# Performance work log

Measured on AMD Instinct MI355X. Metric: run time of the kernel, lower is better.

The kernel has to match this reference:

```python
import math
import jax, jax.numpy as jnp
from jax import lax
import numpy as np

D_MODEL = 1024
BATCH = 16
SEQ = 256
DEPTH = 1
DEC_BATCH = 4
DEC_SEQ = 2048

GRID_W = 64
MIX_WIDTH = D_MODEL
RET_WIDTH = MIX_WIDTH // 2
RET_HEADS = 4
RET_DK = RET_WIDTH // RET_HEADS
RET_DV = RET_DK
S5_WIDTH = MIX_WIDTH - RET_WIDTH
S5_CH = 16
S5_GROUPS = S5_WIDTH // S5_CH
S5_STATE = 64
D_FF = 4 * D_MODEL
CTX_CHUNK = 64
N_DIR = 2
ALPHA = (2 * DEPTH) ** 0.25
BETA = (8 * DEPTH) ** -0.25
LN_EPS = 1e-5
IN_COLS = 4 * RET_WIDTH + S5_WIDTH


def _norm(x):
    xf = x.astype(jnp.float32)
    mu = jnp.mean(xf, axis=-1, keepdims=True)
    var = jnp.mean(jnp.square(xf - mu), axis=-1, keepdims=True)
    return ((xf - mu) * lax.rsqrt(var + LN_EPS)).astype(x.dtype)


def _ln_affine(x, g, b):
    return (_norm(x).astype(jnp.float32) * g.astype(jnp.float32) + b.astype(jnp.float32)).astype(x.dtype)


def _retention_forward(q, k, v, log_gamma, s0, chunk, n_chunks):
    b, h, _, dk = q.shape
    dv = v.shape[-1]
    qc = q.reshape(b, h, n_chunks, chunk, dk)
    kc = k.reshape(b, h, n_chunks, chunk, dk)
    vc = v.reshape(b, h, n_chunks, chunk, dv)
    pos = jnp.arange(chunk, dtype=jnp.float32)
    lg = log_gamma[:, None]
    rel = pos[:, None] - pos[None, :]
    decay_mat = jnp.where(rel[None] >= 0, jnp.exp(lg[..., None] * jnp.maximum(rel, 0.0)[None]), 0.0)
    scores = jnp.einsum('bhnid,bhnjd->bhnij', qc, kc) * decay_mat[None, :, None]
    o_intra = jnp.einsum('bhnij,bhnje->bhnie', scores, vc)
    k_dec = kc * jnp.exp(lg * (chunk - 1 - pos))[None, :, None, :, None]
    kv = jnp.einsum('bhnjd,bhnje->nbhde', k_dec, vc)
    chunk_decay = jnp.exp(log_gamma * chunk)[None, :, None, None]

    def step(s, kv_n):
        return chunk_decay * s + kv_n, s

    s_final, s_prev = lax.scan(step, s0, kv)
    o_inter = jnp.einsum('bhnid,nbhde->bhnie', qc, s_prev) * jnp.exp(lg * (pos + 1.0))[None, :, None, :, None]
    o = (o_intra + o_inter).reshape(b, h, n_chunks * chunk, dv)
    return o, s_final


def _bidir_retention(q, k, v, log_gamma2, s0_2, chunk, n_chunks):
    flip = lambda t: jnp.flip(t, axis=2)
    o_f, s_f = _retention_forward(q, k, v, log_gamma2[0], s0_2[:, 0], chunk, n_chunks)
    o_b, s_b = _retention_forward(flip(q), flip(k), flip(v), log_gamma2[1], s0_2[:, 1], chunk, n_chunks)
    return o_f + flip(o_b), jnp.stack([s_f, s_b], axis=1)


def _lin_combine(e1, e2):
    a1, x1 = e1
    a2, x2 = e2
    return a1 * a2, a2 * x1 + x2


def _s5_scan(u_c, a_re, a_im, log_dt, b_mat, s0):
    l = u_c.shape[1]
    a = lax.complex(a_re, a_im)
    a_dt = a * jnp.exp(log_dt)[:, None]
    a_bar = jnp.exp(a_dt)
    b_bar = ((a_bar - 1.0) / a)[..., None] * b_mat
    bu = jnp.einsum('gpc,blgc->blgp', b_bar, u_c)
    a_all = jnp.broadcast_to(a_bar, bu.shape)
    _, s = lax.associative_scan(_lin_combine, (a_all, bu), axis=1)
    steps = jnp.arange(1, l + 1, dtype=jnp.float32)[:, None, None]
    s = s + jnp.exp(steps * a_dt[None])[None] * s0[:, None]
    return s, s[:, -1]


def _bidir_s5(u, a_re2, a_im2, log_dt2, b_re, b_im, c_re, c_im, d_skip, s0_re2, s0_im2):
    f32 = lambda t: t.astype(jnp.float32)
    u_c = u.astype(jnp.complex64)
    b_mat = lax.complex(f32(b_re), f32(b_im))
    c_mat = lax.complex(f32(c_re), f32(c_im))
    s0 = lax.complex(f32(s0_re2), f32(s0_im2))
    s_f, fin_f = _s5_scan(u_c, f32(a_re2[0]), f32(a_im2[0]), f32(log_dt2[0]), b_mat, s0[:, 0])
    s_b, fin_b = _s5_scan(jnp.flip(u_c, axis=1), f32(a_re2[1]), f32(a_im2[1]), f32(log_dt2[1]), b_mat, s0[:, 1])
    s = s_f + jnp.flip(s_b, axis=1)
    y = jnp.real(jnp.einsum('gcp,blgp->blgc', c_mat, s)) + f32(d_skip).reshape(S5_GROUPS, S5_CH) * u
    fin = jnp.stack([fin_f, fin_b], axis=1)
    return y, jnp.real(fin), jnp.imag(fin)


def _trunk_layer(x, cond, ret_s0, s5_s0_re, s5_s0_im, chunk, n_chunks,
                 w_ada, b_ada, w_in, ret_decay, s5_a_re, s5_a_im, s5_log_dt,
                 s5_b_re, s5_b_im, s5_c_re, s5_c_im, s5_d, w_glu, b_glu, w_out,
                 ln1_g, ln1_b, w_ff1, b_ff1, w_ff2, b_ff2, ln2_g, ln2_b):
    bsz, l, _ = x.shape
    mod = jax.nn.silu(cond) @ w_ada + b_ada
    sh1, sc1, g1, sh2, sc2, g2 = jnp.split(mod[:, None, :], 6, axis=-1)
    h = _norm(x) * (1.0 + sc1) + sh1
    proj = h @ w_in
    q, k, v, g, u = jnp.split(proj, [RET_WIDTH, 2 * RET_WIDTH, 3 * RET_WIDTH, 4 * RET_WIDTH], axis=-1)
    heads = lambda t: t.reshape(bsz, l, RET_HEADS, RET_DK).transpose(0, 2, 1, 3).astype(jnp.float32)
    o_ret, ret_state = _bidir_retention(heads(q), heads(k) * (RET_DK ** -0.5), heads(v),
                                        jax.nn.log_sigmoid(ret_decay.astype(jnp.float32)),
                                        ret_s0.astype(jnp.float32), chunk, n_chunks)
    o_ret = _norm(o_ret).transpose(0, 2, 1, 3).reshape(bsz, l, RET_WIDTH)
    o_ret = o_ret * jax.nn.silu(g.astype(jnp.float32))
    y, s5_re, s5_im = _bidir_s5(u.reshape(bsz, l, S5_GROUPS, S5_CH).astype(jnp.float32),
                                s5_a_re, s5_a_im, s5_log_dt, s5_b_re, s5_b_im, s5_c_re, s5_c_im,
                                s5_d, s5_s0_re, s5_s0_im)
    y = jax.nn.gelu(y.reshape(bsz, l, S5_WIDTH))
    y = y * jax.nn.sigmoid(y @ w_glu.astype(jnp.float32) + b_glu.astype(jnp.float32))
    mix = jnp.concatenate([o_ret, y], axis=-1).astype(x.dtype) @ w_out
    x = _ln_affine(ALPHA * x + g1 * mix, ln1_g, ln1_b)
    h = _norm(x) * (1.0 + sc2) + sh2
    f = jnp.square(jax.nn.relu(h @ w_ff1 + b_ff1)) @ w_ff2 + b_ff2
    x = _ln_affine(ALPHA * x + g2 * f, ln2_g, ln2_b)
    return x, ret_state, s5_re, s5_im


def setup_inputs(seed: int = 0) -> dict:
    key = jax.random.key(seed)
    ks = jax.random.split(key, 40)
    nrm = lambda i, shape, s: s * jax.random.normal(ks[i], shape, jnp.float32)
    ret_init = jnp.asarray(np.log(2.0 ** (5 + np.arange(RET_HEADS)) - 1.0), jnp.float32)
    a_im_init = jnp.asarray(np.pi * np.arange(S5_STATE), jnp.float32)
    inp = {}
    inp["x_prompt"] = nrm(0, (BATCH, SEQ, D_MODEL), 1.0)
    inp["x_sample"] = nrm(1, (DEC_BATCH, DEC_SEQ, D_MODEL), 1.0)
    inp["state_ret"] = nrm(2, (DEC_BATCH, DEPTH, N_DIR, RET_HEADS, RET_DK, RET_DV), 1.0)
    inp["state_s5_re"] = nrm(3, (DEC_BATCH, DEPTH, N_DIR, S5_GROUPS, S5_STATE), 0.1)
    inp["state_s5_im"] = nrm(4, (DEC_BATCH, DEPTH, N_DIR, S5_GROUPS, S5_STATE), 0.1)
    inp["c"] = nrm(5, (DEC_BATCH, D_MODEL), 1.0)
    inp["c_ctx"] = nrm(6, (D_MODEL,), 1.0)
    inp["w_ada"] = nrm(7, (DEPTH, D_MODEL, 6 * D_MODEL), 0.5 * D_MODEL ** -0.5)
    inp["b_ada"] = nrm(8, (DEPTH, 6 * D_MODEL), 0.02)
    inp["w_in"] = nrm(9, (DEPTH, D_MODEL, IN_COLS), D_MODEL ** -0.5)
    inp["ret_decay"] = ret_init + nrm(10, (DEPTH, N_DIR, RET_HEADS), 0.05)
    inp["s5_a_re"] = -0.5 + nrm(11, (DEPTH, N_DIR, S5_GROUPS, S5_STATE), 0.01)
    inp["s5_a_im"] = a_im_init + nrm(12, (DEPTH, N_DIR, S5_GROUPS, S5_STATE), 0.01)
    inp["s5_log_dt"] = jax.random.uniform(ks[13], (DEPTH, N_DIR, S5_GROUPS), jnp.float32, math.log(1e-3), math.log(1e-1))
    inp["s5_b_re"] = nrm(14, (DEPTH, S5_GROUPS, S5_STATE, S5_CH), (2.0 * S5_CH) ** -0.5)
    inp["s5_b_im"] = nrm(15, (DEPTH, S5_GROUPS, S5_STATE, S5_CH), (2.0 * S5_CH) ** -0.5)
    inp["s5_c_re"] = nrm(16, (DEPTH, S5_GROUPS, S5_CH, S5_STATE), (2.0 * S5_STATE) ** -0.5)
    inp["s5_c_im"] = nrm(17, (DEPTH, S5_GROUPS, S5_CH, S5_STATE), (2.0 * S5_STATE) ** -0.5)
    inp["s5_d"] = nrm(18, (DEPTH, S5_WIDTH), 1.0)
    inp["w_glu"] = nrm(19, (DEPTH, S5_WIDTH, S5_WIDTH), S5_WIDTH ** -0.5)
    inp["b_glu"] = nrm(20, (DEPTH, S5_WIDTH), 0.02)
    inp["w_out"] = nrm(21, (DEPTH, MIX_WIDTH, D_MODEL), BETA * MIX_WIDTH ** -0.5)
    inp["ln1_g"] = 1.0 + nrm(22, (DEPTH, D_MODEL), 0.02)
    inp["ln1_b"] = nrm(23, (DEPTH, D_MODEL), 0.02)
    inp["w_ff1"] = nrm(24, (DEPTH, D_MODEL, D_FF), D_MODEL ** -0.5)
    inp["b_ff1"] = nrm(25, (DEPTH, D_FF), 0.02)
    inp["w_ff2"] = nrm(26, (DEPTH, D_FF, D_MODEL), BETA * D_FF ** -0.5)
    inp["b_ff2"] = nrm(27, (DEPTH, D_MODEL), 0.02)
    inp["ln2_g"] = 1.0 + nrm(28, (DEPTH, D_MODEL), 0.02)
    inp["ln2_b"] = nrm(29, (DEPTH, D_MODEL), 0.02)
    return inp


def reference(x_prompt, x_sample, state_ret, state_s5_re, state_s5_im, c, c_ctx,
              w_ada, b_ada, w_in, ret_decay, s5_a_re, s5_a_im, s5_log_dt,
              s5_b_re, s5_b_im, s5_c_re, s5_c_im, s5_d, w_glu, b_glu, w_out,
              ln1_g, ln1_b, w_ff1, b_ff1, w_ff2, b_ff2, ln2_g, ln2_b):
    n_ctx_chunks = x_prompt.shape[1] // CTX_CHUNK
    rows = x_sample.shape[1] // GRID_W
    bp = x_prompt.shape[0]
    zeros_ret = jnp.zeros((bp, N_DIR, RET_HEADS, RET_DK, RET_DV), jnp.float32)
    zeros_s5 = jnp.zeros((bp, N_DIR, S5_GROUPS, S5_STATE), jnp.float32)
    y_p, y_s = x_prompt, x_sample
    rets, s5rs, s5is = [], [], []
    for layer in range(DEPTH):
        params = (w_ada[layer], b_ada[layer], w_in[layer], ret_decay[layer], s5_a_re[layer], s5_a_im[layer],
                  s5_log_dt[layer], s5_b_re[layer], s5_b_im[layer], s5_c_re[layer], s5_c_im[layer], s5_d[layer],
                  w_glu[layer], b_glu[layer], w_out[layer], ln1_g[layer], ln1_b[layer], w_ff1[layer], b_ff1[layer],
                  w_ff2[layer], b_ff2[layer], ln2_g[layer], ln2_b[layer])
        y_p, r_st, s5_re, s5_im = _trunk_layer(y_p, c_ctx[None, :], zeros_ret, zeros_s5, zeros_s5,
                                               CTX_CHUNK, n_ctx_chunks, *params)
        rets.append(r_st)
        s5rs.append(s5_re)
        s5is.append(s5_im)
        y_s, _, _, _ = _trunk_layer(y_s, c, state_ret[:, layer], state_s5_re[:, layer], state_s5_im[:, layer],
                                    GRID_W, rows, *params)
    new_state_ret = jnp.stack(rets, axis=1)
    new_state_s5_re = jnp.stack(s5rs, axis=1)
    new_state_s5_im = jnp.stack(s5is, axis=1)
    return (y_p, y_s, new_state_ret, new_state_s5_re, new_state_s5_im)
```

## Files before the change

kernel.hip:

```cpp
#include <hip/hip_runtime.h>
#include <cstdio>
#include <cstdint>
namespace pg8 {
#define PG8_LAS __attribute__((address_space(3)))
typedef unsigned short bf16_t;
typedef short bf16x8 __attribute__((ext_vector_type(8)));
typedef float f32x4 __attribute__((ext_vector_type(4)));
typedef unsigned u32x4 __attribute__((ext_vector_type(4)));
constexpr int BM = 256, BK = 64, HALF = 128, HTB = HALF * BK * 2  , STAGE_BYTES = 8 * HTB, NXCD = 8, WGM = 8;

__host__ __device__ __forceinline__ int lds_byte(int r, int c) { const int st = (r >> 4) * 2 + (c >> 5), rr = r & 15, cc = c & 31, ob = rr * 64 + cc * 2; return st * 1024 + (ob ^ (((ob >> 9) & 1) << 5)); }
__host__ __device__ __forceinline__ void stage_rc(int b, int& R, int& C) { const int st = b / 1024, sb = b % 1024, swz = sb ^ (((sb >> 9) & 1) << 5); R = (st >> 1) * 16 + swz / 64; C = (st & 1) * 32 + (swz % 64) / 2; }
__host__ __device__ __forceinline__ int perm32(int rho) { const int n = rho >> 4, i = rho & 15; return 8 * (i >> 2) + 4 * n + (i & 3); }

struct Unit { int pm, pn; };
struct Gemm { const bf16_t* A; const bf16_t* Bt; int M, N, K; };

struct StaticOrder {
    int nM, nN, nwg, G, c;
    __host__ __device__ void init(int M, int N, int G_, int c_) { nM = M / BM; nN = N / BM; nwg = nM * nN; G = G_; c = c_; }
    __host__ __device__ bool next(int i, Unit& u) const {
        const long L = (long)i * G + c; if (L >= nwg) return false;
        int wgid = (int)L; { const int q = nwg / NXCD, r = nwg % NXCD, xcd = wgid % NXCD, off = wgid / NXCD; wgid = (xcd < r ? xcd * (q + 1) : r * (q + 1) + (xcd - r) * q) + off; }
        const int nig = WGM * nN, gid = wgid / nig, fm = gid * WGM, gsz = (nM - fm) < WGM ? (nM - fm) : WGM;
// ... 9 lines not shown
    const f32x2 av = __builtin_elementwise_abs(v), d = av * 0.2316418882f + 1.0f;
    f32x2 t; t.x = __builtin_amdgcn_rcpf(d.x); t.y = __builtin_amdgcn_rcpf(d.y);
    f32x2 q = t * 0.5307027145f + (-0.7265760135f); q = q * t + 0.7107068705f; q = q * t + (-0.142248368f); q = q * t + 0.127414796f; q = q * t;
    const f32x2 s = (v * v) * (-0.72134752044f);
    f32x2 e; e.x = __builtin_amdgcn_exp2f(s.x); e.y = __builtin_amdgcn_exp2f(s.y);
    const f32x2 m = v * (q * e), r = v - m;
    f32x2 o; o.x = v.x < 0.f ? m.x : r.x; o.y = v.y < 0.f ? m.y : r.y; return o;
}

template <int ACT  > struct EpiBf16 {
    static constexpr bool PERM = true, AFTER_DRAIN = false; static_assert(ACT == 0 || ACT == 1, "EpiBf16: ACT is 0 (none) or 1 (gelu_pk)");
    bf16_t* O; int ldc; const float* bias; int split_cols; size_t split_stride; float scale0;
    __device__ __forceinline__ void operator()(const f32x4 (&acc)[2][2][4][2], const Unit& u, int wr, int wc, int fr, int fq) const {
        const int row0 = u.pm * BM + wr * 64 + fr; int colt = u.pn * BM; bf16_t* base = O;
        float sc = 1.f; if (split_cols) { const int t = colt / split_cols; base += (size_t)t * split_stride; colt -= t * split_cols; if (t == 0) sc = scale0; }
        const int col0 = colt + wc * 32 + 8 * fq, bcol0 = u.pn * BM + wc * 32 + 8 * fq;
        f32x4 bv[2][2];
#pragma unroll
        for (int bj = 0; bj < 2; ++bj)
#pragma unroll
            for (int n = 0; n < 2; ++n) bv[bj][n] = bias ? *(const f32x4*)(bias + bcol0 + bj * HALF + 4 * n) : (f32x4){0.f, 0.f, 0.f, 0.f};
#pragma unroll
        for (int ai = 0; ai < 2; ++ai)
#pragma unroll
            for (int m = 0; m < 4; ++m) { bf16_t* rowp = base + (size_t)(row0 + ai * HALF + m * 16) * ldc + col0;
#pragma unroll
                for (int bj = 0; bj < 2; ++bj) { f32x4 v0 = acc[ai][bj][m][0] + bv[bj][0], v1 = acc[ai][bj][m][1] + bv[bj][1];
                    if (ACT == 1) { f32x2 a = gelu_pk((f32x2){v0[0], v0[1]}), b = gelu_pk((f32x2){v0[2], v0[3]}), c = gelu_pk((f32x2){v1[0], v1[1]}), d = gelu_pk((f32x2){v1[2], v1[3]});
                        v0 = (f32x4){a.x, a.y, b.x, b.y}; v1 = (f32x4){c.x, c.y, d.x, d.y}; }
                    v0 = v0 * sc; v1 = v1 * sc; u32x4 w; w.x = cvt_pk_bf16(v0[0], v0[1]); w.y = cvt_pk_bf16(v0[2], v0[3]); w.z = cvt_pk_bf16(v1[0], v1[1]); w.w = cvt_pk_bf16(v1[2], v1[3]);
                    *(u32x4*)(rowp + bj * HALF) = w; } }
    }
};
struct EpiSqRelu {
    static constexpr bool PERM = true, AFTER_DRAIN = false;
    bf16_t* O; int ldc; const float* bias;
    __device__ __forceinline__ void operator()(const f32x4 (&acc)[2][2][4][2], const Unit& u, int wr, int wc, int fr, int fq) const {
        const int row0 = u.pm * BM + wr * 64 + fr; const int col0 = u.pn * BM + wc * 32 + 8 * fq;
        f32x4 bv[2][2];
#pragma unroll
        for (int bj = 0; bj < 2; ++bj)
#pragma unroll
            for (int n = 0; n < 2; ++n) bv[bj][n] = *(const f32x4*)(bias + col0 + bj * HALF + 4 * n);
#pragma unroll
        for (int ai = 0; ai < 2; ++ai)
#pragma unroll
            for (int m = 0; m < 4; ++m) { bf16_t* rowp = O + (size_t)(row0 + ai * HALF + m * 16) * ldc + col0;
#pragma unroll
                for (int bj = 0; bj < 2; ++bj) { f32x4 v0 = acc[ai][bj][m][0] + bv[bj][0], v1 = acc[ai][bj][m][1] + bv[bj][1];
#pragma unroll
                    for (int e = 0; e < 4; ++e) { const float a = fmaxf(v0[e], 0.f), b = fmaxf(v1[e], 0.f); v0[e] = a * a; v1[e] = b * b; }
                    u32x4 w; w.x = cvt_pk_bf16(v0[0], v0[1]); w.y = cvt_pk_bf16(v0[2], v0[3]); w.z = cvt_pk_bf16(v1[0], v1[1]); w.w = cvt_pk_bf16(v1[2], v1[3]);
                    *(u32x4*)(rowp + bj * HALF) = w; } }
    }
};
struct EpiGlu {
    static constexpr bool PERM = true, AFTER_DRAIN = false;
    const bf16_t* Y; int ldy; bf16_t* O; int ldo; int ocol0; const float* bias;
    __device__ __forceinline__ void operator()(const f32x4 (&acc)[2][2][4][2], const Unit& u, int wr, int wc, int fr, int fq) const {
        const int row0 = u.pm * BM + wr * 64 + fr; const int col0 = u.pn * BM + wc * 32 + 8 * fq;
        f32x4 bv[2][2];
#pragma unroll
        for (int bj = 0; bj < 2; ++bj)
#pragma unroll
            for (int n = 0; n < 2; ++n) bv[bj][n] = *(const f32x4*)(bias + col0 + bj * HALF + 4 * n);
#pragma unroll
// ... 156 lines not shown
#undef PG8_SCHED
}
}
#ifndef PG8_SP2
#define PG8_SP2 true
#endif
#ifndef PG8_ALIGN
#define PG8_ALIGN true
#endif
constexpr int NWAVES = 8;
constexpr int D = 1024, NTOK = 12288, NCTX = 4096, INC = 2560, FF = 4096, SW = 512;
constexpr int N_RET_UNITS = 192;
constexpr int N_S5_ITEMS = 192;
constexpr float LN_EPS = 1e-5f;
constexpr float ALPHA = 1.18920711500272f;
constexpr float KSCALE = 0.08838834764831845f;
constexpr float LOG2E = 1.4426950408889634f;

constexpr size_t MiB = 1u << 20;
constexpr size_t WS_CTL = 0, CTL_ZERO_BYTES = 64 * 1024;
constexpr size_t WS_MOD = 1 * MiB;
constexpr size_t WS_ABAR = 2 * MiB, WS_AT = WS_ABAR + 64 * 1024, WS_BTAB = WS_ABAR + 128 * 1024, WS_CTAB = WS_ABAR + 512 * 1024;
constexpr size_t WS_WIN = 4 * MiB, WS_WGLU = 9 * MiB, WS_WOUT = 10 * MiB, WS_WFF1 = 12 * MiB, WS_WFF2 = 20 * MiB;
constexpr size_t WS_H = 28 * MiB;
constexpr size_t WS_X1 = 52 * MiB;
constexpr size_t WS_PROJ = 100 * MiB;
constexpr size_t WS_KV = 160 * MiB;
constexpr size_t WS_E = 176 * MiB;
constexpr size_t WS_MIX = 184 * MiB;
constexpr size_t WS_YG = 208 * MiB;
constexpr size_t WS_FFH = 100 * MiB;
constexpr size_t WS_TZY = 220 * MiB;
constexpr size_t WS_WE = 228 * MiB;
constexpr size_t WS_END = 232 * MiB;
constexpr int CW_BAR = 4096;

constexpr int RING_BYTES = 131072, S5_LDS_BYTES = 2 * 128 * 528, LDSCTL_OFF = S5_LDS_BYTES, MISC_OFF = LDSCTL_OFF + 320, LDS_BYTES = 147456;
static_assert(S5_LDS_BYTES >= RING_BYTES && MISC_OFF + 128 <= LDS_BYTES, "LDS map");

#define GAS __attribute__((address_space(1)))
#define LAS __attribute__((address_space(3)))
typedef unsigned short bf16;
typedef unsigned v4u __attribute__((ext_vector_type(4)));
typedef float f32x4 __attribute__((ext_vector_type(4)));
typedef float f32x2 __attribute__((ext_vector_type(2)));
typedef short bf16x8 __attribute__((ext_vector_type(8)));
#define LDS_WAIT() asm volatile("s_waitcnt lgkmcnt(0)" ::: "memory")
typedef __bf16 bf16x2_t __attribute__((ext_vector_type(2)));
__device__ __forceinline__ unsigned pk2(float lo, float hi) { unsigned r; asm("v_cvt_pk_bf16_f32 %0, %1, %2" : "=v"(r) : "v"(lo), "v"(hi)); return r; }
__device__ __forceinline__ unsigned f2bf(float f) { return pk2(f, f) & 0xffffu; }
__device__ __forceinline__ unsigned pk2c(float lo, float hi) { const f32x2 v = {lo, hi}; const bf16x2_t b = __builtin_convertvector(v, bf16x2_t); return __builtin_bit_cast(unsigned, b); }
__device__ __forceinline__ float bf2f(unsigned short b) { return __uint_as_float((unsigned)b << 16); }
__device__ __forceinline__ float bflo(unsigned w) { return __uint_as_float(w << 16); }
__device__ __forceinline__ float bfhi(unsigned w) { return __uint_as_float(w & 0xffff0000u); }

#define XB_TMO      128
#define XB_XCNT(j)  (256  + 64 * (j))
#define XB_XSUB(j)  (1280 + 64 * (j))
#define XB_XGEN(j)  (2304 + 64 * (j))
#define XB_TOP      3328
#define XB_TOPGEN   3392
#define XCD_BAR_WORDS 3456
#define XB_SPIN_CAP (1u << 18)
__device__ __forceinline__ unsigned xb_ld(unsigned* p)              { return __hip_atomic_load(p, __ATOMIC_RELAXED, __HIP_MEMORY_SCOPE_AGENT); }
__device__ __forceinline__ unsigned xb_add(unsigned* p, unsigned v) { return __hip_atomic_fetch_add(p, v, __ATOMIC_RELAXED, __HIP_MEMORY_SCOPE_AGENT); }
__device__ __forceinline__ unsigned xb_xcc_id() { return (unsigned)__builtin_amdgcn_s_getreg((3 << 11) | 20) & 0xFu; }
#define XB_SPIN(cond, bar) do { unsigned _sp = 0; while (cond) { __builtin_amdgcn_s_sleep(1); \
// ... 183 lines not shown
__device__ __forceinline__ void row_load(const float* xrow, int lane, f32x4 (&v)[4]) {
    const GAS f32x4* xr = (const GAS f32x4*)xrow + lane;
#pragma unroll
    for (int j = 0; j < 4; ++j) v[j] = xr[64 * j];
}
__device__ __forceinline__ void row_norm(f32x4 (&v)[4]) {
    float s = 0.f;
#pragma unroll
    for (int j = 0; j < 4; ++j) s += (v[j].x + v[j].y) + (v[j].z + v[j].w);
    const float mean = wave_sum(s) * (1.f / D); float s2 = 0.f;
#pragma unroll
    for (int j = 0; j < 4; ++j) { v[j] = v[j] - mean; s2 += (v[j].x * v[j].x + v[j].y * v[j].y) + (v[j].z * v[j].z + v[j].w * v[j].w); }
    const float rstd = 1.f / sqrtf(wave_sum(s2) * (1.f / D) + LN_EPS);
#pragma unroll
    for (int j = 0; j < 4; ++j) v[j] = v[j] * rstd;
}
__device__ __forceinline__ void row_mod_store(const f32x4 (&v)[4], const float* sh, const float* scl, bf16* orow, int lane) {
    GAS unsigned long long* o8 = (GAS unsigned long long*)orow + lane;
#pragma unroll
    for (int j = 0; j < 4; ++j) { const f32x4 a = *((const GAS f32x4*)sh + lane + 64 * j), b = *((const GAS f32x4*)scl + lane + 64 * j);
        const f32x4 r = v[j] * (b + 1.f) + a;
        o8[64 * j] = (unsigned long long)pk2(r.x, r.y) | ((unsigned long long)pk2(r.z, r.w) << 32); }
}
__device__ __forceinline__ int cond_of_row(int m) { return m < NCTX ? 0 : 1 + ((m - NCTX) >> 11); }

struct RetUnit { int b, h, sc, row0, lu; bool ctx; };
__device__ __forceinline__ RetUnit ret_unit(int u) {
    RetUnit r; r.ctx = u < 64;
    if (r.ctx) { r.b = u >> 2; r.h = u & 3; r.sc = 0; r.row0 = r.b * 256; r.lu = 0; }
    else { const int lu = u - 64; r.lu = lu; r.b = lu >> 5; r.h = (lu >> 3) & 3; r.sc = lu & 7; r.row0 = NCTX + r.b * 2048 + r.sc * 256; }
    return r;
}
#define MFMA16(a, b, c) __builtin_amdgcn_mfma_f32_16x16x32_bf16((a), (b), (c), 0, 0, 0)

__device__ __forceinline__ void ret_states_unit(LAS unsigned char* lds, int u, int tid, const bf16* proj, const float* ret_decay, bf16* kvws, float* out_state) {
    const int lane = tid & 63, w = __builtin_amdgcn_readfirstlane(tid >> 6), fr = lane & 15, fq = lane >> 4;
    const RetUnit U = ret_unit(u);
    const float lgf = log2_sigmoid(ret_decay[U.h]), lgb = log2_sigmoid(ret_decay[4 + U.h]);
    LAS bf16* Vt = (LAS bf16*)lds; LAS bf16* Kft = (LAS bf16*)(lds + 18432); LAS bf16* Kbt = (LAS bf16*)(lds + 36864);
    f32x4 acc[2][8];
#pragma unroll
    for (int a = 0; a < 2; ++a)
#pragma unroll
        for (int c = 0; c < 8; ++c) acc[a][c] = (f32x4){0.f, 0.f, 0.f, 0.f};
    const int dir = w >> 2, dkb = (w & 3) * 32;
    v4u kreg[2], vreg[2];
#define R1_LOAD(sl) do { _Pragma("unroll") for (int i = 0; i < 2; ++i) { const int idx = tid + 512 * i, tt = idx & 63, ch = idx >> 6; \
        const bf16* rp = proj + (size_t)(U.row0 + 64 * (sl) + tt) * INC + U.h * 128 + ch * 8; kreg[i] = *(const GAS v4u*)(rp + 512); vreg[i] = *(const GAS v4u*)(rp + 1024); } } while (0)
    R1_LOAD(0);
    for (int sl = 0; sl < 4; ++sl) {
        __syncthreads();
#pragma unroll
        for (int i = 0; i < 2; ++i) { const int idx = tid + 512 * i, tt = idx & 63, ch = idx >> 6, tl = 64 * sl + tt;
            const float wf = __builtin_amdgcn_exp2f((float)(255 - tl) * lgf), wb = __builtin_amdgcn_exp2f((float)tl * lgb);
            const unsigned kw[4] = {kreg[i].x, kreg[i].y, kreg[i].z, kreg[i].w}, vw[4] = {vreg[i].x, vreg[i].y, vreg[i].z, vreg[i].w};
#pragma unroll
            for (int e = 0; e < 4; ++e) { const int r0 = (ch * 8 + 2 * e) * 72 + tt, r1 = r0 + 72;
                Vt[r0] = (bf16)(vw[e] & 0xffffu); Vt[r1] = (bf16)(vw[e] >> 16);
                const float k0 = bflo(kw[e]), k1 = bfhi(kw[e]);
                Kft[r0] = (bf16)f2bf(k0 * wf); Kft[r1] = (bf16)f2bf(k1 * wf); Kbt[r0] = (bf16)f2bf(k0 * wb); Kbt[r1] = (bf16)f2bf(k1 * wb); } }
        __syncthreads();
        if (sl < 3) R1_LOAD(sl + 1);
        const LAS bf16* Kt = dir ? Kbt : Kft;
        bf16x8 af[2][2];
#pragma unroll
        for (int rb = 0; rb < 2; ++rb)
#pragma unroll
            for (int ks = 0; ks < 2; ++ks) af[rb][ks] = *(const LAS bf16x8*)(Kt + (dkb + 16 * rb + fr) * 72 + 32 * ks + 8 * fq);
#pragma unroll
        for (int cb = 0; cb < 8; ++cb)
#pragma unroll
            for (int ks = 0; ks < 2; ++ks) { const bf16x8 bfr = *(const LAS bf16x8*)(Vt + (16 * cb + fr) * 72 + 32 * ks + 8 * fq);
#pragma unroll
                for (int rb = 0; rb < 2; ++rb) acc[rb][cb] = MFMA16(af[rb][ks], bfr, acc[rb][cb]); }
    }
#undef R1_LOAD
    if (U.ctx) { float* o = out_state + (size_t)((U.b * 2 + dir) * 4 + U.h) * 16384;
#pragma unroll
        for (int rb = 0; rb < 2; ++rb)
#pragma unroll
            for (int cb = 0; cb < 8; ++cb)
#pragma unroll
                for (int r = 0; r < 4; ++r) o[(dkb + 16 * rb + 4 * fq + r) * 128 + 16 * cb + fr] = acc[rb][cb][r]; }
    else { bf16* o = kvws + ((size_t)U.lu * 2 + dir) * 16384;
#pragma unroll
        for (int rb = 0; rb < 2; ++rb)
#pragma unroll
            for (int cb = 0; cb < 8; ++cb) { const unsigned long long pk = (unsigned long long)pk2c(acc[rb][cb][0], acc[rb][cb][1]) | ((unsigned long long)pk2c(acc[rb][cb][2], acc[rb][cb][3]) << 32);
                *(GAS unsigned long long*)(o + (16 * cb + fr) * 128 + dkb + 16 * rb + 4 * fq) = pk; } }
}

__device__ __forceinline__ bf16x8 scale8(bf16x8 q, float s) {
    const v4u u = __builtin_bit_cast(v4u, q); v4u r;
    r.x = pk2(bflo(u.x) * s, bfhi(u.x) * s); r.y = pk2(bflo(u.y) * s, bfhi(u.y) * s); r.z = pk2(bflo(u.z) * s, bfhi(u.z) * s); r.w = pk2(bflo(u.w) * s, bfhi(u.w) * s);
    return __builtin_bit_cast(bf16x8, r);
}
__device__ __forceinline__ void ret_out_unit(LAS unsigned char* lds, int u, int tid, const bf16* proj, const float* ret_decay, const bf16* kvws, const float* state_ret, bf16* mix) {
    const int lane = tid & 63, w = __builtin_amdgcn_readfirstlane(tid >> 6), fr = lane & 15, fq = lane >> 4;
    const RetUnit U = ret_unit(u);
    const float lgf = log2_sigmoid(ret_decay[U.h]), lgb = log2_sigmoid(ret_decay[4 + U.h]);
    LAS bf16* Ks = (LAS bf16*)lds;
    LAS bf16* Vt = (LAS bf16*)(lds + 17408);
    LAS bf16* Ps = (LAS bf16*)(lds + 35840 + w * 4608);
    bf16x8 qf[2][4];
#pragma unroll
    for (int rb = 0; rb < 2; ++rb)
#pragma unroll
        for (int ks = 0; ks < 4; ++ks) qf[rb][ks] = *(const GAS bf16x8*)(proj + (size_t)(U.row0 + 32 * w + 16 * rb + fr) * INC + U.h * 128 + 32 * ks + 8 * fq);
    f32x4 o[2][8];
#pragma unroll
    for (int a = 0; a < 2; ++a)
#pragma unroll
        for (int c = 0; c < 8; ++c) o[a][c] = (f32x4){0.f, 0.f, 0.f, 0.f};
    v4u kreg[2], vreg[2];
#define R2_LOAD(j) do { _Pragma("unroll") for (int i = 0; i < 2; ++i) { const int idx = tid + 512 * i; \
        kreg[i] = *(const GAS v4u*)(proj + (size_t)(U.row0 + 64 * (j) + (idx >> 4)) * INC + 512 + U.h * 128 + (idx & 15) * 8); \
        vreg[i] = *(const GAS v4u*)(proj + (size_t)(U.row0 + 64 * (j) + (idx & 63)) * INC + 1024 + U.h * 128 + (idx >> 6) * 8); } } while (0)
    R2_LOAD(0);
    for (int j = 0; j < 4; ++j) {
        __syncthreads();
#pragma unroll
        for (int i = 0; i < 2; ++i) { const int idx = tid + 512 * i;
            *(LAS v4u*)(Ks + (idx >> 4) * 136 + (idx & 15) * 8) = kreg[i];
            { const int tt = idx & 63, ch = idx >> 6; const unsigned vw[4] = {vreg[i].x, vreg[i].y, vreg[i].z, vreg[i].w};
#pragma unroll
              for (int e = 0; e < 4; ++e) { Vt[(ch * 8 + 2 * e) * 72 + tt] = (bf16)(vw[e] & 0xffffu); Vt[(ch * 8 + 2 * e + 1) * 72 + tt] = (bf16)(vw[e] >> 16); } } }
        __syncthreads();
        if (j < 3) R2_LOAD(j + 1);
#pragma unroll
        for (int cb = 0; cb < 4; ++cb) {
            bf16x8 kf[4];
#pragma unroll
            for (int ks = 0; ks < 4; ++ks) kf[ks] = *(const LAS bf16x8*)(Ks + (16 * cb + fr) * 136 + 32 * ks + 8 * fq);
#pragma unroll
            for (int rb = 0; rb < 2; ++rb) { f32x4 sc4 = (f32x4){0.f, 0.f, 0.f, 0.f};
#pragma unroll
                for (int ks = 0; ks < 4; ++ks) sc4 = MFMA16(qf[rb][ks], kf[ks], sc4);
#pragma unroll
                for (int r = 0; r < 4; ++r) { const int d = (32 * w + 16 * rb + 4 * fq + r) - (64 * j + 16 * cb + fr);
                    const float dec = d > 0 ? __builtin_amdgcn_exp2f((float)d * lgf) : (d < 0 ? __builtin_amdgcn_exp2f((float)(-d) * lgb) : 2.f);
                    Ps[(16 * rb + 4 * fq + r) * 72 + 16 * cb + fr] = (bf16)f2bf(sc4[r] * dec); } } }
        LDS_WAIT();
        bf16x8 pf[2][2];
#pragma unroll
        for (int rb = 0; rb < 2; ++rb)
#pragma unroll
            for (int ks = 0; ks < 2; ++ks) pf[rb][ks] = *(const LAS bf16x8*)(Ps + (16 * rb + fr) * 72 + 32 * ks + 8 * fq);
#pragma unroll
        for (int cb = 0; cb < 8; ++cb)
#pragma unroll
            for (int ks = 0; ks < 2; ++ks) { const bf16x8 vf = *(const LAS bf16x8*)(Vt + (16 * cb + fr) * 72 + 32 * ks + 8 * fq);
#pragma unroll
                for (int rb = 0; rb < 2; ++rb) o[rb][cb] = MFMA16(pf[rb][ks], vf, o[rb][cb]); }
    }
#undef R2_LOAD
    if (!U.ctx) {
        for (int dir = 0; dir < 2; ++dir) {
            const float lg = dir ? lgb : lgf;
            float rs[2];
#pragma unroll
            for (int rb = 0; rb < 2; ++rb) { const int i = 32 * w + 16 * rb + fr; rs[rb] = __builtin_amdgcn_exp2f((float)(dir ? (256 - i) : (i + 1)) * lg); }
            for (int s2 = 0; s2 < 2; ++s2) {
                __syncthreads();
                { const int dv = tid >> 2, q4 = tid & 3;
                  const int lub = U.lu & ~7;
                  const float wgt0 = __builtin_amdgcn_exp2f(256.f * (float)(dir ? (7 - U.sc) : U.sc) * lg);
                  const float* s0p = state_ret + (size_t)((U.b * 2 + dir) * 4 + U.h) * 16384 + dv;
#pragma unroll
                  for (int hh = 0; hh < 2; ++hh) {
                      const int dk0 = 64 * s2 + 16 * q4 + 8 * hh;
                      float a[8];
#pragma unroll
                      for (int e = 0; e < 8; ++e) a[e] = wgt0 * s0p[(dk0 + e) * 128];
#pragma unroll
                      for (int s = 0; s < 8; ++s) { const bool use = dir ? (s > U.sc) : (s < U.sc);
                          const float wgt = use ? __builtin_amdgcn_exp2f(256.f * (float)(dir ? (s - U.sc - 1) : (U.sc - 1 - s)) * lg) : 0.f;
                          const v4u t0 = *(const GAS v4u*)(kvws + ((size_t)(lub + s) * 2 + dir) * 16384 + dv * 128 + dk0);
                          a[0] += wgt * bflo(t0.x); a[1] += wgt * bfhi(t0.x); a[2] += wgt * bflo(t0.y); a[3] += wgt * bfhi(t0.y);
                          a[4] += wgt * bflo(t0.z); a[5] += wgt * bfhi(t0.z); a[6] += wgt * bflo(t0.w); a[7] += wgt * bfhi(t0.w); }
                      v4u w0; w0.x = pk2(a[0], a[1]); w0.y = pk2(a[2], a[3]); w0.z = pk2(a[4], a[5]); w0.w = pk2(a[6], a[7]);
                      *(LAS v4u*)(Vt + dv * 72 + 16 * q4 + 8 * hh) = w0; } }
                __syncthreads();
                bf16x8 qs[2][2];
#pragma unroll
// ... 6 lines not shown
                        for (int rb = 0; rb < 2; ++rb) o[rb][cb] = MFMA16(qs[rb][ks], vf, o[rb][cb]); }
            }
        }
    }
    int lane2 = lane; asm volatile("" : "+v"(lane2));
    const int fr2 = lane2 & 15, fq2 = lane2 >> 4;
#pragma unroll
    for (int rb = 0; rb < 2; ++rb)
#pragma unroll
        for (int r = 0; r < 4; ++r) {
            float sm = 0.f;
#pragma unroll
            for (int cb = 0; cb < 8; ++cb) sm += o[rb][cb][r];
            const float mean = sum16(sm) * (1.f / 128.f); float q = 0.f;
#pragma unroll
            for (int cb = 0; cb < 8; ++cb) { const float d = o[rb][cb][r] - mean; q += d * d; }
            const float rstd = 1.f / sqrtf(sum16(q) * (1.f / 128.f) + LN_EPS);
            const size_t tok = (size_t)(U.row0 + 32 * w + 16 * rb + 4 * fq2 + r);
            const bf16* gp = proj + tok * INC + 1536 + U.h * 128 + fr2; bf16* mp = mix + tok * D + U.h * 128 + fr2;
#pragma unroll
            for (int cb = 0; cb < 8; ++cb) { const float g = bf2f(gp[16 * cb]); mp[16 * cb] = (bf16)f2bf((o[rb][cb][r] - mean) * rstd * siluf(g)); }
        }
}

struct S5Ptrs { const bf16* proj; const f32x2* a16; const bf16* tzy; const bf16* we; const float* s0_re; const float* s0_im; bf16* yg; float* out_re; float* out_im; };
__device__ __forceinline__ void s5_item(LAS unsigned char* lds, int it, int tid, const S5Ptrs& P) {
    const int lane = tid & 63, w = __builtin_amdgcn_readfirstlane(tid >> 6), fr = lane & 15, fq = lane >> 4;
    const int g = it / 6, j6 = it - 6 * g;
    const bool ctx = j6 < 2;
    const int tokbase = ctx ? j6 * 2048 : NCTX + (j6 - 2) * 2048;
    LAS unsigned char* UL = lds;
    LAS unsigned char* EL = lds + 67584;
    {
        const bf16* up = P.proj + (size_t)tokbase * INC + 2048 + g * 16;
        v4u t[8];
#pragma unroll
        for (int i = 0; i < 8; ++i) { const int pc = tid + 512 * i, tok = pc >> 1, hf = pc & 1; t[i] = *(const GAS v4u*)(up + (size_t)tok * INC + 8 * hf); }
#pragma unroll
        for (int i = 0; i < 8; ++i) { const int pc = tid + 512 * i, tok = pc >> 1, hf = pc & 1; *(LAS v4u*)(UL + (tok >> 4) * 528 + (tok & 15) * 32 + 16 * hf) = t[i]; }
    }
    __syncthreads();
#define S5_LDU(dst, rb) do { _Pragma("unroll") for (int ks = 0; ks < 8; ++ks) dst[ks] = *(const LAS bf16x8*)(UL + (16 * (rb) + fr) * 528 + (2 * ks + (fq >> 1)) * 32 + 16 * (fq & 1)); } while (0)
    {
        bf16x8 bE[2][8];
#pragma unroll
        for (int nb = 0; nb < 2; ++nb)
#pragma unroll
            for (int ks = 0; ks < 8; ++ks) bE[nb][ks] = *(const GAS bf16x8*)(P.we + ((size_t)g * 256 + 16 * (2 * w + nb) + fr) * 256 + 32 * ks + 8 * fq);
        for (int rb = 0; rb < 8; ++rb) {
            bf16x8 aU[8]; S5_LDU(aU, rb);
#pragma unroll
            for (int nb = 0; nb < 2; ++nb) { f32x4 acc = (f32x4){0.f, 0.f, 0.f, 0.f};
#pragma unroll
                for (int ks = 0; ks < 8; ++ks) acc = MFMA16(bE[nb][ks], aU[ks], acc);
                *(LAS unsigned long long*)(EL + (16 * rb + fr) * 528 + (16 * (2 * w + nb) + 4 * fq) * 2) = (unsigned long long)pk2c(acc[0], acc[1]) | ((unsigned long long)pk2c(acc[2], acc[3]) << 32); }
        }
    }
    __syncthreads();
    {
        const int nseq = ctx ? 8 : 1, cps = ctx ? 16 : 128;
        for (int q = w; q < 2 * nseq; q += NWAVES) {
            const int seq = q >> 1, dir = q & 1;
            const f32x2 A = P.a16[(dir * 32 + g) * 64 + lane];
            float sre = 0.f, sim = 0.f;
            if (!ctx) { const int si = (((j6 - 2) * 2 + dir) * 32 + g) * 64 + lane; sre = P.s0_re[si]; sim = P.s0_im[si]; }
            LAS bf16* base = (LAS bf16*)(EL + dir * 256) + lane;
            for (int i0 = 0; i0 < cps; i0 += 8) {
                float ere[8], eim[8];
#pragma unroll
                for (int i = 0; i < 8; ++i) { const int k = seq * cps + (dir ? cps - 1 - (i0 + i) : i0 + i); ere[i] = bf2f(base[k * 264]); eim[i] = bf2f(base[k * 264 + 64]); }
// ... 28 lines not shown
        }
    }
#undef S5_LDU
}

struct Args { const float* in[30]; float* out; unsigned char* ws; };
__global__ void __launch_bounds__(NWAVES * 64, 2) fwd_kernel(Args args) {
    extern __shared__ __attribute__((aligned(16))) unsigned char lds_raw[];
    LAS unsigned char* lds = (LAS unsigned char*)lds_raw;
    volatile LAS unsigned* MISC = (volatile LAS unsigned*)(lds + MISC_OFF);
    const int tid = threadIdx.x, lane = tid & 63, wave = __builtin_amdgcn_readfirstlane(tid >> 6);
    const int G = gridDim.x, bid = blockIdx.x;
    const int gw = bid * NWAVES + wave, NGW = G * NWAVES;
    unsigned char* ws = args.ws;
    for (int u = tid; u < (LDS_BYTES - LDSCTL_OFF) / 4; u += NWAVES * 64) ((LAS unsigned*)(lds + LDSCTL_OFF))[u] = 0u;
    __syncthreads();
    XcdBarrier bar = xcd_barrier_post((unsigned*)(ws + WS_CTL) + CW_BAR, MISC + 8);

    const float* x_prompt = args.in[0]; const float* x_sample = args.in[1]; const float* state_ret = args.in[2];
    const float* state_s5_re = args.in[3]; const float* state_s5_im = args.in[4]; const float* c_lat = args.in[5]; const float* c_ctx = args.in[6];
    const float* w_ada = args.in[7]; const float* b_ada = args.in[8]; const float* w_in = args.in[9]; const float* ret_decay = args.in[10];
    const float* s5_a_re = args.in[11]; const float* s5_a_im = args.in[12]; const float* s5_log_dt = args.in[13];
    const float* s5_b_re = args.in[14]; const float* s5_b_im = args.in[15]; const float* s5_c_re = args.in[16]; const float* s5_c_im = args.in[17];
    const float* s5_d = args.in[18]; const float* w_glu = args.in[19]; const float* b_glu = args.in[20]; const float* w_out = args.in[21];
    const float* ln1_g = args.in[22]; const float* ln1_b = args.in[23]; const float* w_ff1 = args.in[24]; const float* b_ff1 = args.in[25];
    const float* w_ff2 = args.in[26]; const float* b_ff2 = args.in[27]; const float* ln2_g = args.in[28]; const float* ln2_b = args.in[29];
    float* out = args.out;
    float* out_y = out;
    float* out_state = out + (size_t)NTOK * D;
    float* out_s5re = out_state + (size_t)16 * 2 * 4 * 128 * 128;
    float* out_s5im = out_s5re + 16 * 2 * 32 * 64;

    float* mod = (float*)(ws + WS_MOD);
    f32x2* a16tab = (f32x2*)(ws + WS_AT); bf16* TZY = (bf16*)(ws + WS_TZY); bf16* WE = (bf16*)(ws + WS_WE);
    bf16* WinT = (bf16*)(ws + WS_WIN); bf16* WgluT = (bf16*)(ws + WS_WGLU); bf16* WoutT = (bf16*)(ws + WS_WOUT); bf16* Wff1T = (bf16*)(ws + WS_WFF1); bf16* Wff2T = (bf16*)(ws + WS_WFF2);
    bf16* H = (bf16*)(ws + WS_H); float* X1 = (float*)(ws + WS_X1); bf16* PROJ = (bf16*)(ws + WS_PROJ); bf16* KV = (bf16*)(ws + WS_KV);
    bf16* MIX = (bf16*)(ws + WS_MIX); bf16* YG = (bf16*)(ws + WS_YG); bf16* FFH = (bf16*)(ws + WS_FFH);

    {
        if (bid < 192) p0_mod_item(lds, bid, tid, c_ctx, c_lat, w_ada, b_ada, mod);
        else p0_s5tab_item(lds, (bid - 192) >> 1, (bid - 192) & 1, tid, s5_a_re, s5_a_im, s5_log_dt, s5_b_re, s5_b_im, s5_c_re, s5_c_im, s5_d, a16tab, TZY, WE);
        __syncthreads();
        LAS float* scr = (LAS float*)(lds + wave * 16384);
        constexpr int I_IN = (D / 64) * (INC / 32), I_GLU = (SW / 64) * (SW / 32), I_OUT = (D / 64) * (D / 32), I_F1 = (D / 64) * (FF / 32), I_F2 = (FF / 64) * (D / 32);
        constexpr int NITEMS = I_IN + I_GLU + I_OUT + I_F1 + I_F2;
        if (bid < 192) for (int it = gw; it < NITEMS; it += 192 * NWAVES) {
            int r = it;
            if (r < I_IN) { p0_transpose_item(w_in, D, INC, WinT, scr, r, lane, 512, 1024, KSCALE); continue; } r -= I_IN;
            if (r < I_GLU) { p0_transpose_item(w_glu, SW, SW, WgluT, scr, r, lane, 0, 0, 1.f); continue; } r -= I_GLU;
            if (r < I_OUT) { p0_transpose_item(w_out, D, D, WoutT, scr, r, lane, 0, 0, 1.f); continue; } r -= I_OUT;
            if (r < I_F1) { p0_transpose_item(w_ff1, D, FF, Wff1T, scr, r, lane, 0, 0, 1.f); continue; } r -= I_F1;
            p0_transpose_item(w_ff2, FF, D, Wff2T, scr, r, lane, 0, 0, 1.f);
        }
    }
    xcd_barrier(bar);

    for (int m = gw; m < NTOK; m += NGW) {
        const float* xr = m < NCTX ? x_prompt + (size_t)m * D : x_sample + (size_t)(m - NCTX) * D;
        const float* mp = mod + cond_of_row(m) * 6144;
        f32x4 v[4]; row_load(xr, lane, v); row_norm(v); row_mod_store(v, mp, mp + 1024, H + (size_t)m * D, lane);
    }
    xcd_barrier(bar);

    {
        pg8::Gemm g{H, WinT, NTOK, INC, D}; pg8::StaticOrder S; S.init(NTOK, INC, G, bid);
        pg8::EpiBf16<0> Ep{PROJ, INC, nullptr, 0, 0, 1.f};
        pg8::gemm_phase<pg8::EpiBf16<0>, pg8::StaticOrder, PG8_ALIGN, PG8_SP2>(lds, g, S, Ep);
    }
    xcd_barrier(bar);

    S5Ptrs SP{PROJ, a16tab, TZY, WE, state_s5_re, state_s5_im, YG, out_s5re, out_s5im};
    if (bid < N_RET_UNITS) { int tidp = tid; asm volatile("" : "+v"(tidp));
        ret_states_unit(lds, bid, tidp, PROJ, ret_decay, KV, out_state);
        __syncthreads();
        s5_item(lds, bid, tidp, SP); }
    xcd_barrier(bar);

    if (bid < N_RET_UNITS) { int tidp = tid; asm volatile("" : "+v"(tidp)); ret_out_unit(lds, bid, tidp, PROJ, ret_decay, KV, state_ret, MIX); }
    {
        pg8::Gemm g{YG, WgluT, NTOK, SW, SW}; pg8::StaticOrder S; S.init(NTOK, SW, G - N_RET_UNITS, bid < N_RET_UNITS ? (1 << 20) : bid - N_RET_UNITS);
        pg8::EpiGlu Ep{YG, SW, MIX, D, 512, b_glu};
        pg8::gemm_phase<pg8::EpiGlu, pg8::StaticOrder, PG8_ALIGN, PG8_SP2>(lds, g, S, Ep);
    }
    xcd_barrier(bar);

    {
        pg8::Gemm g{MIX, WoutT, NTOK, D, D}; pg8::StaticOrder S; S.init(NTOK, D, G, bid);
        pg8::EpiRes Ep{x_prompt, x_sample, out_y, nullptr, mod, 2048, ALPHA};
        pg8::gemm_phase<pg8::EpiRes, pg8::StaticOrder, PG8_ALIGN, PG8_SP2>(lds, g, S, Ep);
    }
    xcd_barrier(bar);

    for (int m = gw; m < NTOK; m += NGW) {
        const float* mp = mod + cond_of_row(m) * 6144;
        f32x4 v[4]; row_load(out_y + (size_t)m * D, lane, v); row_norm(v);
        GAS f32x4* xo = (GAS f32x4*)(X1 + (size_t)m * D) + lane;
#pragma unroll
        for (int j = 0; j < 4; ++j) { v[j] = v[j] * *((const GAS f32x4*)ln1_g + lane + 64 * j) + *((const GAS f32x4*)ln1_b + lane + 64 * j); xo[64 * j] = v[j]; }
        row_norm(v); row_mod_store(v, mp + 3072, mp + 4096, H + (size_t)m * D, lane);
    }
    xcd_barrier(bar);

    {
        pg8::Gemm g{H, Wff1T, NTOK, FF, D}; pg8::StaticOrder S; S.init(NTOK, FF, G, bid);
        pg8::EpiSqRelu Ep{FFH, FF, b_ff1};
        pg8::gemm_phase<pg8::EpiSqRelu, pg8::StaticOrder, PG8_ALIGN, PG8_SP2>(lds, g, S, Ep);
    }
    xcd_barrier(bar);
// ... 36 lines not shown
```

Measured before the change: 558.4 us.

## Split S5 input to group-major buffer, use transposed LDS reads, rebalance scan blocks

The input-projection epilogue now writes the S5 input columns into a separate group-major buffer, so each S5 item reads contiguous memory instead of strided rows. Retention state and output units store K and V row-major in LDS and build MFMA fragments with ds_read_tr16 transposed reads, replacing scalar transposed LDS stores. The scan phase gives S5 items and retention-state units to separate blocks, with each remaining block running three retention units, rather than every block doing both in sequence. This costs extra workspace memory and relies on N_S5_ITEMS and the unit count splitting evenly across blocks.

Result: faster. 542.4 us (-2.9%).

```diff
diff --git a/kernel.hip b/kernel.hip
--- a/kernel.hip
+++ b/kernel.hip
@@ -65,6 +65,24 @@
                     *(u32x4*)(rowp + bj * HALF) = w; } }
     }
 };
+struct EpiProj {
+    static constexpr bool PERM = true, AFTER_DRAIN = false;
+    bf16_t* O; int ldc; bf16_t* U; int M;
+    __device__ __forceinline__ void operator()(const f32x4 (&acc)[2][2][4][2], const Unit& u, int wr, int wc, int fr, int fq) const {
+        const int row0 = u.pm * BM + wr * 64 + fr; const int col0 = u.pn * BM + wc * 32 + 8 * fq;
+#pragma unroll
+        for (int ai = 0; ai < 2; ++ai)
+#pragma unroll
+            for (int m = 0; m < 4; ++m) { const int row = row0 + ai * HALF + m * 16;
+#pragma unroll
+                for (int bj = 0; bj < 2; ++bj) { const f32x4 v0 = acc[ai][bj][m][0] + 0.f, v1 = acc[ai][bj][m][1] + 0.f;
+                    u32x4 w; w.x = cvt_pk_bf16(v0[0], v0[1]); w.y = cvt_pk_bf16(v0[2], v0[3]); w.z = cvt_pk_bf16(v1[0], v1[1]); w.w = cvt_pk_bf16(v1[2], v1[3]);
+                    const int col = col0 + bj * HALF;
+                    if (u.pn < 8) *(u32x4*)(O + (size_t)row * ldc + col) = w;
+                    else { const int uc = col - 2048; *(u32x4*)(U + ((size_t)(uc >> 4) * M + row) * 16 + (uc & 8)) = w; } } }
+    }
+};
+
 struct EpiSqRelu {
     static constexpr bool PERM = true, AFTER_DRAIN = false;
     bf16_t* O; int ldc; const float* bias;
@@ -287,7 +305,8 @@
 constexpr size_t WS_FFH = 100 * MiB;
 constexpr size_t WS_TZY = 220 * MiB;
 constexpr size_t WS_WE = 228 * MiB;
-constexpr size_t WS_END = 232 * MiB;
+constexpr size_t WS_U = 232 * MiB;
+constexpr size_t WS_END = 244 * MiB;
 constexpr int CW_BAR = 4096;
 
 constexpr int RING_BYTES = 131072, S5_LDS_BYTES = 2 * 128 * 528, LDSCTL_OFF = S5_LDS_BYTES, MISC_OFF = LDSCTL_OFF + 320, LDS_BYTES = 147456;
@@ -537,12 +556,19 @@
     return r;
 }
 #define MFMA16(a, b, c) __builtin_amdgcn_mfma_f32_16x16x32_bf16((a), (b), (c), 0, 0, 0)
+typedef short s16x4 __attribute__((ext_vector_type(4)));
+__device__ __forceinline__ bf16x8 tr_frag(const LAS bf16* T, int pitch, int k0, int c0, int fr) {
+    const LAS bf16* p = T + (k0 + (fr >> 2)) * pitch + c0 + 4 * (fr & 3);
+    const s16x4 lo = __builtin_amdgcn_ds_read_tr16_b64_v4i16((LAS s16x4*)p);
+    const s16x4 hi = __builtin_amdgcn_ds_read_tr16_b64_v4i16((LAS s16x4*)(p + 4 * pitch));
+    return (bf16x8){lo[0], lo[1], lo[2], lo[3], hi[0], hi[1], hi[2], hi[3]};
+}
 
 __device__ __forceinline__ void ret_states_unit(LAS unsigned char* lds, int u, int tid, const bf16* proj, const float* ret_decay, bf16* kvws, float* out_state) {
     const int lane = tid & 63, w = __builtin_amdgcn_readfirstlane(tid >> 6), fr = lane & 15, fq = lane >> 4;
     const RetUnit U = ret_unit(u);
     const float lgf = log2_sigmoid(ret_decay[U.h]), lgb = log2_sigmoid(ret_decay[4 + U.h]);
-    LAS bf16* Vt = (LAS bf16*)lds; LAS bf16* Kft = (LAS bf16*)(lds + 18432); LAS bf16* Kbt = (LAS bf16*)(lds + 36864);
+    LAS bf16* Vs = (LAS bf16*)lds; LAS bf16* Kfs = (LAS bf16*)(lds + 17408); LAS bf16* Kbs = (LAS bf16*)(lds + 34816);
     f32x4 acc[2][8];
 #pragma unroll
     for (int a = 0; a < 2; ++a)
@@ -550,32 +576,31 @@
         for (int c = 0; c < 8; ++c) acc[a][c] = (f32x4){0.f, 0.f, 0.f, 0.f};
     const int dir = w >> 2, dkb = (w & 3) * 32;
     v4u kreg[2], vreg[2];
-#define R1_LOAD(sl) do { _Pragma("unroll") for (int i = 0; i < 2; ++i) { const int idx = tid + 512 * i, tt = idx & 63, ch = idx >> 6; \
-        const bf16* rp = proj + (size_t)(U.row0 + 64 * (sl) + tt) * INC + U.h * 128 + ch * 8; kreg[i] = *(const GAS v4u*)(rp + 512); vreg[i] = *(const GAS v4u*)(rp + 1024); } } while (0)
+#define R1_LOAD(sl) do { _Pragma("unroll") for (int i = 0; i < 2; ++i) { const int idx = tid + 512 * i; \
+        const bf16* rp = proj + (size_t)(U.row0 + 64 * (sl) + (idx >> 4)) * INC + U.h * 128 + (idx & 15) * 8; kreg[i] = *(const GAS v4u*)(rp + 512); vreg[i] = *(const GAS v4u*)(rp + 1024); } } while (0)
     R1_LOAD(0);
     for (int sl = 0; sl < 4; ++sl) {
         __syncthreads();
 #pragma unroll
-        for (int i = 0; i < 2; ++i) { const int idx = tid + 512 * i, tt = idx & 63, ch = idx >> 6, tl = 64 * sl + tt;
+        for (int i = 0; i < 2; ++i) { const int idx = tid + 512 * i, tt = idx >> 4, ch = idx & 15, tl = 64 * sl + tt;
             const float wf = __builtin_amdgcn_exp2f((float)(255 - tl) * lgf), wb = __builtin_amdgcn_exp2f((float)tl * lgb);
-            const unsigned kw[4] = {kreg[i].x, kreg[i].y, kreg[i].z, kreg[i].w}, vw[4] = {vreg[i].x, vreg[i].y, vreg[i].z, vreg[i].w};
-#pragma unroll
-            for (int e = 0; e < 4; ++e) { const int r0 = (ch * 8 + 2 * e) * 72 + tt, r1 = r0 + 72;
-                Vt[r0] = (bf16)(vw[e] & 0xffffu); Vt[r1] = (bf16)(vw[e] >> 16);
-                const float k0 = bflo(kw[e]), k1 = bfhi(kw[e]);
-                Kft[r0] = (bf16)f2bf(k0 * wf); Kft[r1] = (bf16)f2bf(k1 * wf); Kbt[r0] = (bf16)f2bf(k0 * wb); Kbt[r1] = (bf16)f2bf(k1 * wb); } }
+            const unsigned kw[4] = {kreg[i].x, kreg[i].y, kreg[i].z, kreg[i].w};
+            v4u kf4, kb4;
+            kf4.x = pk2(bflo(kw[0]) * wf, bfhi(kw[0]) * wf); kf4.y = pk2(bflo(kw[1]) * wf, bfhi(kw[1]) * wf); kf4.z = pk2(bflo(kw[2]) * wf, bfhi(kw[2]) * wf); kf4.w = pk2(bflo(kw[3]) * wf, bfhi(kw[3]) * wf);
+            kb4.x = pk2(bflo(kw[0]) * wb, bfhi(kw[0]) * wb); kb4.y = pk2(bflo(kw[1]) * wb, bfhi(kw[1]) * wb); kb4.z = pk2(bflo(kw[2]) * wb, bfhi(kw[2]) * wb); kb4.w = pk2(bflo(kw[3]) * wb, bfhi(kw[3]) * wb);
+            *(LAS v4u*)(Vs + tt * 136 + ch * 8) = vreg[i]; *(LAS v4u*)(Kfs + tt * 136 + ch * 8) = kf4; *(LAS v4u*)(Kbs + tt * 136 + ch * 8) = kb4; }
         __syncthreads();
         if (sl < 3) R1_LOAD(sl + 1);
-        const LAS bf16* Kt = dir ? Kbt : Kft;
+        const LAS bf16* Kd = dir ? Kbs : Kfs;
         bf16x8 af[2][2];
 #pragma unroll
         for (int rb = 0; rb < 2; ++rb)
 #pragma unroll
-            for (int ks = 0; ks < 2; ++ks) af[rb][ks] = *(const LAS bf16x8*)(Kt + (dkb + 16 * rb + fr) * 72 + 32 * ks + 8 * fq);
+            for (int ks = 0; ks < 2; ++ks) af[rb][ks] = tr_frag(Kd, 136, 32 * ks + 8 * fq, dkb + 16 * rb, fr);
 #pragma unroll
         for (int cb = 0; cb < 8; ++cb)
 #pragma unroll
-            for (int ks = 0; ks < 2; ++ks) { const bf16x8 bfr = *(const LAS bf16x8*)(Vt + (16 * cb + fr) * 72 + 32 * ks + 8 * fq);
+            for (int ks = 0; ks < 2; ++ks) { const bf16x8 bfr = tr_frag(Vs, 136, 32 * ks + 8 * fq, 16 * cb, fr);
 #pragma unroll
                 for (int rb = 0; rb < 2; ++rb) acc[rb][cb] = MFMA16(af[rb][ks], bfr, acc[rb][cb]); }
     }
@@ -605,8 +630,9 @@
     const RetUnit U = ret_unit(u);
     const float lgf = log2_sigmoid(ret_decay[U.h]), lgb = log2_sigmoid(ret_decay[4 + U.h]);
     LAS bf16* Ks = (LAS bf16*)lds;
-    LAS bf16* Vt = (LAS bf16*)(lds + 17408);
-    LAS bf16* Ps = (LAS bf16*)(lds + 35840 + w * 4608);
+    LAS bf16* Vs = (LAS bf16*)(lds + 17408);
+    LAS bf16* Vt = (LAS bf16*)(lds + 34816);
+    LAS bf16* Ps = (LAS bf16*)(lds + 53248 + w * 4608);
     bf16x8 qf[2][4];
 #pragma unroll
     for (int rb = 0; rb < 2; ++rb)
@@ -620,16 +646,14 @@
     v4u kreg[2], vreg[2];
 #define R2_LOAD(j) do { _Pragma("unroll") for (int i = 0; i < 2; ++i) { const int idx = tid + 512 * i; \
         kreg[i] = *(const GAS v4u*)(proj + (size_t)(U.row0 + 64 * (j) + (idx >> 4)) * INC + 512 + U.h * 128 + (idx & 15) * 8); \
-        vreg[i] = *(const GAS v4u*)(proj + (size_t)(U.row0 + 64 * (j) + (idx & 63)) * INC + 1024 + U.h * 128 + (idx >> 6) * 8); } } while (0)
+        vreg[i] = *(const GAS v4u*)(proj + (size_t)(U.row0 + 64 * (j) + (idx >> 4)) * INC + 1024 + U.h * 128 + (idx & 15) * 8); } } while (0)
     R2_LOAD(0);
     for (int j = 0; j < 4; ++j) {
         __syncthreads();
 #pragma unroll
         for (int i = 0; i < 2; ++i) { const int idx = tid + 512 * i;
             *(LAS v4u*)(Ks + (idx >> 4) * 136 + (idx & 15) * 8) = kreg[i];
-            { const int tt = idx & 63, ch = idx >> 6; const unsigned vw[4] = {vreg[i].x, vreg[i].y, vreg[i].z, vreg[i].w};
-#pragma unroll
-              for (int e = 0; e < 4; ++e) { Vt[(ch * 8 + 2 * e) * 72 + tt] = (bf16)(vw[e] & 0xffffu); Vt[(ch * 8 + 2 * e + 1) * 72 + tt] = (bf16)(vw[e] >> 16); } } }
+            *(LAS v4u*)(Vs + (idx >> 4) * 136 + (idx & 15) * 8) = vreg[i]; }
         __syncthreads();
         if (j < 3) R2_LOAD(j + 1);
 #pragma unroll
@@ -654,7 +678,7 @@
 #pragma unroll
         for (int cb = 0; cb < 8; ++cb)
 #pragma unroll
-            for (int ks = 0; ks < 2; ++ks) { const bf16x8 vf = *(const LAS bf16x8*)(Vt + (16 * cb + fr) * 72 + 32 * ks + 8 * fq);
+            for (int ks = 0; ks < 2; ++ks) { const bf16x8 vf = tr_frag(Vs, 136, 32 * ks + 8 * fq, 16 * cb, fr);
 #pragma unroll
                 for (int rb = 0; rb < 2; ++rb) o[rb][cb] = MFMA16(pf[rb][ks], vf, o[rb][cb]); }
     }
@@ -727,10 +751,10 @@
     LAS unsigned char* UL = lds;
     LAS unsigned char* EL = lds + 67584;
     {
-        const bf16* up = P.proj + (size_t)tokbase * INC + 2048 + g * 16;
+        const bf16* up = P.proj + ((size_t)g * NTOK + tokbase) * 16;
         v4u t[8];
 #pragma unroll
-        for (int i = 0; i < 8; ++i) { const int pc = tid + 512 * i, tok = pc >> 1, hf = pc & 1; t[i] = *(const GAS v4u*)(up + (size_t)tok * INC + 8 * hf); }
+        for (int i = 0; i < 8; ++i) { const int pc = tid + 512 * i; t[i] = *(const GAS v4u*)(up + (size_t)pc * 8); }
 #pragma unroll
         for (int i = 0; i < 8; ++i) { const int pc = tid + 512 * i, tok = pc >> 1, hf = pc & 1; *(LAS v4u*)(UL + (tok >> 4) * 528 + (tok & 15) * 32 + 16 * hf) = t[i]; }
     }
@@ -825,7 +849,7 @@
     float* out_s5im = out_s5re + 16 * 2 * 32 * 64;
 
     float* mod = (float*)(ws + WS_MOD);
-    f32x2* a16tab = (f32x2*)(ws + WS_AT); bf16* TZY = (bf16*)(ws + WS_TZY); bf16* WE = (bf16*)(ws + WS_WE);
+    f32x2* a16tab = (f32x2*)(ws + WS_AT); bf16* TZY = (bf16*)(ws + WS_TZY); bf16* WE = (bf16*)(ws + WS_WE); bf16* UG = (bf16*)(ws + WS_U);
     bf16* WinT = (bf16*)(ws + WS_WIN); bf16* WgluT = (bf16*)(ws + WS_WGLU); bf16* WoutT = (bf16*)(ws + WS_WOUT); bf16* Wff1T = (bf16*)(ws + WS_WFF1); bf16* Wff2T = (bf16*)(ws + WS_WFF2);
     bf16* H = (bf16*)(ws + WS_H); float* X1 = (float*)(ws + WS_X1); bf16* PROJ = (bf16*)(ws + WS_PROJ); bf16* KV = (bf16*)(ws + WS_KV);
     bf16* MIX = (bf16*)(ws + WS_MIX); bf16* YG = (bf16*)(ws + WS_YG); bf16* FFH = (bf16*)(ws + WS_FFH);
@@ -857,16 +881,15 @@
 
     {
         pg8::Gemm g{H, WinT, NTOK, INC, D}; pg8::StaticOrder S; S.init(NTOK, INC, G, bid);
-        pg8::EpiBf16<0> Ep{PROJ, INC, nullptr, 0, 0, 1.f};
-        pg8::gemm_phase<pg8::EpiBf16<0>, pg8::StaticOrder, PG8_ALIGN, PG8_SP2>(lds, g, S, Ep);
+        pg8::EpiProj Ep{PROJ, INC, UG, NTOK};
+        pg8::gemm_phase<pg8::EpiProj, pg8::StaticOrder, PG8_ALIGN, PG8_SP2>(lds, g, S, Ep);
     }
     xcd_barrier(bar);
 
-    S5Ptrs SP{PROJ, a16tab, TZY, WE, state_s5_re, state_s5_im, YG, out_s5re, out_s5im};
-    if (bid < N_RET_UNITS) { int tidp = tid; asm volatile("" : "+v"(tidp));
-        ret_states_unit(lds, bid, tidp, PROJ, ret_decay, KV, out_state);
-        __syncthreads();
-        s5_item(lds, bid, tidp, SP); }
+    S5Ptrs SP{UG, a16tab, TZY, WE, state_s5_re, state_s5_im, YG, out_s5re, out_s5im};
+    { int tidp = tid; asm volatile("" : "+v"(tidp));
+      if (bid < N_S5_ITEMS) s5_item(lds, bid, tidp, SP);
+      else for (int i = 0; i < 3; ++i) ret_states_unit(lds, (bid - N_S5_ITEMS) * 3 + i, tidp, PROJ, ret_decay, KV, out_state); }
     xcd_barrier(bar);
 
     if (bid < N_RET_UNITS) { int tidp = tid; asm volatile("" : "+v"(tidp)); ret_out_unit(lds, bid, tidp, PROJ, ret_decay, KV, state_ret, MIX); }
```
